# Optimization experiments

Measured on AMD Instinct MI355X. Metric: run time of the kernel, lower is better.

## Reference

```python
import math
import jax, jax.numpy as jnp
from jax import lax

D_MODEL = 1024
BATCH = 4
SEQ = 8192
DEPTH = 4

GRID_W = 64
CTX_LEN = 256
HEAD_DIM = 64
MIX_WIDTH = D_MODEL
N_GROUPS = 4
GROUP_WIDTH = MIX_WIDTH // N_GROUPS
DIFF_HEADS = GROUP_WIDTH // HEAD_DIM
DIFF_QK_DIM = HEAD_DIM // 2
SWA_HEADS = GROUP_WIDTH // HEAD_DIM
SWA_KV_HEADS = 2
SWA_GROUP = SWA_HEADS // SWA_KV_HEADS
SWA_WINDOW = 128
SWA_BLOCK = 128
NA_HEADS = GROUP_WIDTH // HEAD_DIM
NA_ROWS_MAX = 8
NA_COLS = 16
SCONV_CH = GROUP_WIDTH
SCONV_WIDTH = 3
D_FF = 2816
FFN_CONV_WIDTH = 3
Q_BLOCK = 128
ROPE_THETA = 10000.0
EPS = 1e-6
NEG_INF = -1e30

A_Q = DIFF_HEADS * 2 * DIFF_QK_DIM
A_K = A_Q
A_V = DIFF_HEADS * HEAD_DIM
A_COLS = A_Q + A_K + A_V
B_Q = SWA_HEADS * HEAD_DIM
B_KV = SWA_KV_HEADS * HEAD_DIM
B_COLS = B_Q + 2 * B_KV
C_W = NA_HEADS * HEAD_DIM
C_COLS = 3 * C_W
D_COLS = 3 * SCONV_CH
IN_COLS = A_COLS + B_COLS + C_COLS + D_COLS


def rmsnorm(x, w):
    xf = x.astype(jnp.float32)
    y = xf * lax.rsqrt(jnp.mean(xf * xf, axis=-1, keepdims=True) + EPS)
    return (y * w.astype(jnp.float32)).astype(x.dtype)


def modulate(x, shift, scale):
    return x * (1.0 + scale) + shift


def dwconv3(x, w):
    xp = jnp.pad(x, ((0, 0), (1, 1), (0, 0)))
    return xp[:, :-2] * w[0] + xp[:, 1:-1] * w[1] + xp[:, 2:] * w[2]


def axial_rope_angles(n_tokens, dim):
    t = jnp.arange(n_tokens)
    rows = (t // GRID_W).astype(jnp.float32)
    cols = (t % GRID_W).astype(jnp.float32)
    quarter = dim // 4
    freqs = ROPE_THETA ** (-(jnp.arange(quarter, dtype=jnp.float32) / quarter))
    return rows[:, None] * freqs[None], cols[:, None] * freqs[None]


def _rot_half(x, ang):
    cos = jnp.cos(ang).astype(x.dtype)
    sin = jnp.sin(ang).astype(x.dtype)
    x1, x2 = jnp.split(x, 2, axis=-1)
    return jnp.concatenate([x1 * cos - x2 * sin, x2 * cos + x1 * sin], axis=-1)


def apply_axial_rope(x, ang_row, ang_col):
    half = x.shape[-1] // 2
    return jnp.concatenate([_rot_half(x[..., :half], ang_row), _rot_half(x[..., half:], ang_col)], axis=-1)


def merge_heads(o):
    b, h, s, d = o.shape
    return o.transpose(0, 2, 1, 3).reshape(b, s, h * d)


def diff_attention(h_l, h_c, lam_q1, lam_k1, lam_q2, lam_k2, subln_w, layer_idx, ang_row, ang_col, need_ctx):
    f32 = jnp.float32
    lambda_init = 0.8 - 0.6 * math.exp(-0.3 * layer_idx)
    lam = (jnp.exp(jnp.sum(lam_q1.astype(f32) * lam_k1.astype(f32)))
           - jnp.exp(jnp.sum(lam_q2.astype(f32) * lam_k2.astype(f32))) + lambda_init)
    scale = DIFF_QK_DIM ** -0.5

    def qkv(h):
        b, s, _ = h.shape
        q = h[..., :A_Q].reshape(b, s, DIFF_HEADS, 2, DIFF_QK_DIM).transpose(0, 2, 3, 1, 4)
        k = h[..., A_Q:A_Q + A_K].reshape(b, s, DIFF_HEADS, 2, DIFF_QK_DIM).transpose(0, 2, 3, 1, 4)
        v = h[..., A_Q + A_K:].reshape(b, s, DIFF_HEADS, HEAD_DIM).transpose(0, 2, 1, 3)
        return q, k, v

    def attend(q, k, v):
        s = jnp.einsum('bhiqd,bhikd->bhiqk', q, k).astype(f32) * scale
        p = jax.nn.softmax(s, axis=-1)
        w = (p[:, :, 0] - lam * p[:, :, 1]).astype(v.dtype)
        o = jnp.einsum('bhqk,bhkd->bhqd', w, v)
        return rmsnorm(o, subln_w) * (1.0 - lambda_init)

    ql, kl, vl = qkv(h_l)
    qc, kc, vc = qkv(h_c)
    ql = apply_axial_rope(ql, ang_row, ang_col)
    kl = apply_axial_rope(kl, ang_row, ang_col)
    k_all = jnp.concatenate([kl, kc], axis=3)
    v_all = jnp.concatenate([vl, vc], axis=2)
    b, h, _, s, d = ql.shape
    nb = s // Q_BLOCK
    qb = ql.reshape(b, h, 2, nb, Q_BLOCK, d).transpose(3, 0, 1, 2, 4, 5)
    ob = lax.map(lambda q: attend(q, k_all, v_all), qb)
    o_l = merge_heads(ob.transpose(1, 2, 0, 3, 4).reshape(b, h, s, HEAD_DIM))
    o_c = merge_heads(attend(qc, kc, vc)) if need_ctx else None
    return o_l, o_c


def window_gqa(h_l, h_c, sink, ang_row, ang_col, need_ctx):
    f32 = jnp.float32
    scale = HEAD_DIM ** -0.5
    sink_f = sink.astype(f32).reshape(SWA_KV_HEADS, SWA_GROUP)

    def qkv(h):
        b, s, _ = h.shape
        q = h[..., :B_Q].reshape(b, s, SWA_KV_HEADS, SWA_GROUP, HEAD_DIM).transpose(0, 2, 3, 1, 4)
        k = h[..., B_Q:B_Q + B_KV].reshape(b, s, SWA_KV_HEADS, HEAD_DIM).transpose(0, 2, 1, 3)
        v = h[..., B_Q + B_KV:].reshape(b, s, SWA_KV_HEADS, HEAD_DIM).transpose(0, 2, 1, 3)
        return q, k, v

    ql, kl, vl = qkv(h_l)
    qc, kc, vc = qkv(h_c)
    ql = apply_axial_rope(ql, ang_row, ang_col)
    kl = apply_axial_rope(kl, ang_row, ang_col)
    b, _, _, s, d = ql.shape
    n_ctx = kc.shape[2]
    nb = s // SWA_BLOCK
    pad = ((0, 0), (0, 0), (SWA_BLOCK, SWA_BLOCK), (0, 0))
    kp = jnp.pad(kl, pad).reshape(b, SWA_KV_HEADS, nb + 2, SWA_BLOCK, d)
    vp = jnp.pad(vl, pad).reshape(b, SWA_KV_HEADS, nb + 2, SWA_BLOCK, d)
    kband = jnp.concatenate([kp[:, :, 0:nb], kp[:, :, 1:nb + 1], kp[:, :, 2:nb + 2]], axis=3)
    vband = jnp.concatenate([vp[:, :, 0:nb], vp[:, :, 1:nb + 1], vp[:, :, 2:nb + 2]], axis=3)
    qb = ql.reshape(b, SWA_KV_HEADS, SWA_GROUP, nb, SWA_BLOCK, d)
    s_loc = jnp.einsum('bkgnqd,bknjd->bkgnqj', qb, kband).astype(f32) * scale
    blk = jnp.arange(nb)[:, None, None]
    qpos = blk * SWA_BLOCK + jnp.arange(SWA_BLOCK)[None, :, None]
    kpos = blk * SWA_BLOCK - SWA_BLOCK + jnp.arange(3 * SWA_BLOCK)[None, None, :]
    band = (jnp.abs(kpos - qpos) <= SWA_WINDOW) & (kpos >= 0) & (kpos < s)
    s_loc = jnp.where(band, s_loc, NEG_INF)
    s_ctx = jnp.einsum('bkgnqd,bkld->bkgnql', qb, kc).astype(f32) * scale
    s_snk = jnp.broadcast_to(sink_f[None, :, :, None, None, None], s_loc.shape[:-1] + (1,))
    p = jax.nn.softmax(jnp.concatenate([s_loc, s_ctx, s_snk], axis=-1), axis=-1)
    nk = 3 * SWA_BLOCK
    o = (jnp.einsum('bkgnqj,bknjd->bkgnqd', p[..., :nk].astype(vl.dtype), vband)
         + jnp.einsum('bkgnql,bkld->bkgnqd', p[..., nk:nk + n_ctx].astype(vl.dtype), vc))
    o_l = merge_heads(o.reshape(b, SWA_HEADS, s, d))
    o_c = None
    if need_ctx:
        sc = jnp.einsum('bkgqd,bkld->bkgql', qc, kc).astype(f32) * scale
        sc_snk = jnp.broadcast_to(sink_f[None, :, :, None, None], sc.shape[:-1] + (1,))
        pc = jax.nn.softmax(jnp.concatenate([sc, sc_snk], axis=-1), axis=-1)
        oc = jnp.einsum('bkgql,bkld->bkgqd', pc[..., :n_ctx].astype(vc.dtype), vc)
        o_c = merge_heads(oc.reshape(b, SWA_HEADS, n_ctx, d))
    return o_l, o_c


def neighborhood_attention(h_l, h_c, rpb, need_ctx):
    f32 = jnp.float32
    scale = HEAD_DIM ** -0.5

    def qkv(h):
        b, s, _ = h.shape
        q = h[..., :C_W].reshape(b, s, NA_HEADS, HEAD_DIM).transpose(0, 2, 1, 3)
        k = h[..., C_W:2 * C_W].reshape(b, s, NA_HEADS, HEAD_DIM).transpose(0, 2, 1, 3)
        v = h[..., 2 * C_W:].reshape(b, s, NA_HEADS, HEAD_DIM).transpose(0, 2, 1, 3)
        return q, k, v

    ql, kl, vl = qkv(h_l)
    qc, kc, vc = qkv(h_c)
    b, h, s, d = ql.shape
    n_ctx = kc.shape[2]
    rows = s // GRID_W
    kr = min(NA_ROWS_MAX, rows)
    qg = ql.reshape(b, h, rows, GRID_W, d)
    kg = kl.reshape(b, h, rows, GRID_W, d)
    vg = vl.reshape(b, h, rows, GRID_W, d)
    r = jnp.arange(rows)
    row_start = jnp.clip(r - kr // 2, 0, rows - kr)
    key_rows = row_start[:, None] + jnp.arange(kr)[None, :]
    krows = jnp.take(kg, key_rows, axis=2)
    vrows = jnp.take(vg, key_rows, axis=2)
    s_loc = jnp.einsum('bhrqd,bhrjcd->bhrqjc', qg, krows).astype(f32) * scale
    cq = jnp.arange(GRID_W)
    col_start = jnp.clip(cq - NA_COLS // 2, 0, GRID_W - NA_COLS)
    ck = jnp.arange(GRID_W)
    col_mask = (ck[None, :] >= col_start[:, None]) & (ck[None, :] < col_start[:, None] + NA_COLS)
    dr = key_rows - r[:, None]
    dc = jnp.clip(ck[None, :] - cq[:, None], -(NA_COLS - 1), NA_COLS - 1)
    bias = rpb[:, (dr + NA_ROWS_MAX - 1)[:, None, :, None], (dc + NA_COLS - 1)[None, :, None, :]]
    s_loc = jnp.where(col_mask[None, None, None, :, None, :], s_loc + bias[None].astype(f32), NEG_INF)
    s_loc = s_loc.reshape(b, h, rows, GRID_W, kr * GRID_W)
    s_ctx = jnp.einsum('bhrqd,bhld->bhrql', qg, kc).astype(f32) * scale
    p = jax.nn.softmax(jnp.concatenate([s_loc, s_ctx], axis=-1), axis=-1)
    nk = kr * GRID_W
    p_loc = p[..., :nk].reshape(b, h, rows, GRID_W, kr, GRID_W).astype(vl.dtype)
    o = (jnp.einsum('bhrqjc,bhrjcd->bhrqd', p_loc, vrows)
         + jnp.einsum('bhrql,bhld->bhrqd', p[..., nk:].astype(vl.dtype), vc))
    o_l = merge_heads(o.reshape(b, h, s, d))
    o_c = None
    if need_ctx:
        sc = jnp.einsum('bhqd,bhkd->bhqk', qc, kc).astype(f32) * scale
        pc = jax.nn.softmax(sc, axis=-1).astype(vc.dtype)
        o_c = merge_heads(jnp.einsum('bhqk,bhkd->bhqd', pc, vc))
    return o_l, o_c


def short_conv_mixer(h_l, h_c, conv_w, need_ctx):
    def run(h):
        bg = h[..., :SCONV_CH]
        cg = h[..., SCONV_CH:2 * SCONV_CH]
        xi = h[..., 2 * SCONV_CH:]
        return bg * dwconv3(cg * xi, conv_w)
    o_l = run(h_l)
    o_c = run(h_c) if need_ctx else None
    return o_l, o_c


def conv_ffn(h, w_up, conv_w, conv_b, w_down):
    u = dwconv3(h @ w_up, conv_w) + conv_b
    g, v = jnp.split(u, 2, axis=-1)
    return (jax.nn.silu(g) * v) @ w_down


def setup_inputs(seed: int = 0) -> dict:
    key = jax.random.key(seed)
# ... rest of the reference not shown
```

## Files before the change

### kernel.hip

```cpp
#include <hip/hip_runtime.h>
#include <hip/hip_cooperative_groups.h>
#include <cstdio>
#include <cstdint>
namespace cg = cooperative_groups;

#ifndef MK_MULTI
#define MK_MULTI 0
#endif

#ifndef REP_IN
#define REP_IN 1
#endif
#ifndef REP_UP
#define REP_UP 1
#endif
#ifndef REP_A
#define REP_A 1
#endif
#ifndef REP_OD
#define REP_OD 1
#endif
#ifndef REP_P
#define REP_P 1
#endif
#ifndef REP_M
#define REP_M 1
#endif

__device__ __forceinline__ int pg8_ltid() { int t = threadIdx.x; asm volatile("" : "+v"(t)); return t; }
namespace pg8 {
#define PG8_LAS __attribute__((address_space(3)))
typedef unsigned short bf16_t;
typedef short bf16x8 __attribute__((ext_vector_type(8)));
typedef float f32x4 __attribute__((ext_vector_type(4)));
typedef unsigned u32x4 __attribute__((ext_vector_type(4)));
constexpr int BM = 256, BK = 64, HALF = 128, HTB = HALF * BK * 2  , STAGE_BYTES = 8 * HTB, NXCD = 8, WGM = 8;

__host__ __device__ __forceinline__ int lds_byte(int r, int c) { const int st = (r >> 4) * 2 + (c >> 5), rr = r & 15, cc = c & 31, ob = rr * 64 + cc * 2; return st * 1024 + (ob ^ (((ob >> 9) & 1) << 5)); }
__host__ __device__ __forceinline__ void stage_rc(int b, int& R, int& C) { const int st = b / 1024, sb = b % 1024, swz = sb ^ (((sb >> 9) & 1) << 5); R = (st >> 1) * 16 + swz / 64; C = (st & 1) * 32 + (swz % 64) / 2; }
__host__ __device__ __forceinline__ int perm32(int rho) { const int n = rho >> 4, i = rho & 15; return 8 * (i >> 2) + 4 * n + (i & 3); }

struct Unit { int pm, pn; };
struct Gemm { const bf16_t* A; const bf16_t* Bt; int M, N, K; };

struct StaticOrder {
    int nM, nN, nwg, G, c;
    __host__ __device__ void init(int M, int N, int G_, int c_) { nM = M / BM; nN = N / BM; nwg = nM * nN; G = G_; c = c_; }
    __host__ __device__ bool next(int i, Unit& u) const {
        const long L = (long)i * G + c; if (L >= nwg) return false;
        int wgid = (int)L; { const int q = nwg / NXCD, r = nwg % NXCD, xcd = wgid % NXCD, off = wgid / NXCD; wgid = (xcd < r ? xcd * (q + 1) : r * (q + 1) + (xcd - r) * q) + off; }
        const int nig = WGM * nN, gid = wgid / nig, fm = gid * WGM, gsz = (nM - fm) < WGM ? (nM - fm) : WGM;
        u.pm = fm + ((wgid % nig) % gsz); u.pn = (wgid % nig) / gsz; return true;
    }
    __device__ __forceinline__ void a_ready(const Unit&) const {}
    __device__ __forceinline__ void done(const Unit&) const {}
};

__device__ __forceinline__ unsigned cvt_pk_bf16(float lo, float hi) { unsigned r; asm volatile("v_cvt_pk_bf16_f32 %0, %1, %2" : "=v"(r) : "v"(lo), "v"(hi)); return r; }
typedef unsigned u32x2 __attribute__((ext_vector_type(2)));

struct OneUnit {
    Unit u;
    __device__ __forceinline__ bool next(int i, Unit& o) const { if (i != 0) return false; o = u; return true; }
    __device__ __forceinline__ void a_ready(const Unit&) const {}
    __device__ __forceinline__ void done(const Unit&) const {}
};
// ... 49 lines not shown
        const int col0 = u.pn * BM + wc * 32 + 4 * fq;
        f32x4 gv[2][2];
#pragma unroll
        for (int bj = 0; bj < 2; ++bj)
#pragma unroll
            for (int n = 0; n < 2; ++n) gv[bj][n] = *(const f32x4*)(modl + slot * 6144 + goff + col0 + bj * HALF + n * 16);
#pragma unroll
        for (int ai = 0; ai < 2; ++ai)
#pragma unroll
            for (int m = 0; m < 4; ++m) {
                const size_t off = (size_t)(row0 + ai * HALF + m * 16) * 1024 + col0;
#pragma unroll
                for (int bj = 0; bj < 2; ++bj)
#pragma unroll
                    for (int n = 0; n < 2; ++n) {
                        const f32x4 bs = *(const f32x4*)(bp + off + bj * HALF + n * 16);
                        *(f32x4*)(op + off + bj * HALF + n * 16) = bs + gv[bj][n] * acc[ai][bj][m][n];
                    }
                asm volatile("" ::: "memory");
            }
    }
};

struct EpiUpConv {
    static constexpr bool PERM = false, AFTER_DRAIN = true;
    bf16_t* ACT; const float* cw; const float* cb;
    static constexpr int TP = 520;
    __device__ __forceinline__ void fused(f32x4 (&acc)[2][2][4][2], const Unit& u, int wr, int wc, int fr, int fq, PG8_LAS unsigned char* lds, int wid, int lane) const {
#pragma unroll
        for (int ai = 0; ai < 2; ++ai)
#pragma unroll
            for (int m = 0; m < 4; ++m) {
                const int row = ai * HALF + wr * 64 + m * 16 + fr;
#pragma unroll
                for (int bj = 0; bj < 2; ++bj)
#pragma unroll
                    for (int n = 0; n < 2; ++n) {
                        const f32x4 v = acc[ai][bj][m][n]; u32x2 w; w.x = cvt_pk_bf16(v[0], v[1]); w.y = cvt_pk_bf16(v[2], v[3]);
                        *(PG8_LAS u32x2*)(lds + row * TP + (bj * HALF + wc * 32 + n * 16 + 4 * fq) * 2) = w;
                    }
            }
        const int tid = wid * 64 + lane, ch = tid & 15;
        const int gcol = u.pn * 128 + ch * 8;
        float wg[3][8], wv[3][8], bg[8], bv[8];
#pragma unroll
        for (int k = 0; k < 3; ++k) {
// ... 22 lines not shown
                    const PG8_LAS unsigned char* rp = lds + (j - 1 + k) * TP + ch * 16;
                    const u32x2 g0 = *(const PG8_LAS u32x2*)rp, g1 = *(const PG8_LAS u32x2*)(rp + 8);
                    const u32x2 v0 = *(const PG8_LAS u32x2*)(rp + 256), v1 = *(const PG8_LAS u32x2*)(rp + 264);
                    const unsigned gw[4] = {g0.x, g0.y, g1.x, g1.y}, vw[4] = {v0.x, v0.y, v1.x, v1.y};
#pragma unroll
                    for (int e = 0; e < 4; ++e) {
                        g[2 * e] += wg[k][2 * e] * __uint_as_float(gw[e] << 16); g[2 * e + 1] += wg[k][2 * e + 1] * __uint_as_float(gw[e] & 0xffff0000u);
                        v[2 * e] += wv[k][2 * e] * __uint_as_float(vw[e] << 16); v[2 * e + 1] += wv[k][2 * e + 1] * __uint_as_float(vw[e] & 0xffff0000u);
                    }
                }
                float o[8];
#pragma unroll
                for (int e = 0; e < 8; ++e) o[e] = g[e] / (1.f + __expf(-g[e])) * v[e];
                u32x4 w; w.x = cvt_pk_bf16(o[0], o[1]); w.y = cvt_pk_bf16(o[2], o[3]); w.z = cvt_pk_bf16(o[4], o[5]); w.w = cvt_pk_bf16(o[6], o[7]);
                *(u32x4*)(ACT + (size_t)(rowbase + t) * 2816 + gcol) = w;
            }
        }
        asm volatile("s_waitcnt lgkmcnt(0)" ::: "memory"); __builtin_amdgcn_s_barrier(); asm volatile("" ::: "memory");
    }
};
template <class Epi, class Sched, bool ALIGN_EPI = false, bool SP2 = false>
__device__ __forceinline__ void gemm_phase(PG8_LAS unsigned char* lds, const Gemm g, const Sched& S, const Epi& E) {
    const int tid = pg8_ltid(), wid = __builtin_amdgcn_readfirstlane(tid >> 6), lane = tid & 63, wr = wid >> 2, wc = wid & 3, fr = lane & 15, fq = lane >> 4;
    const int K = g.K, nt = K / BK;
    unsigned voffA[2], voffB[2];
#pragma unroll
    for (int i = 0; i < 2; ++i) { int R, C; stage_rc(tid * 16 + i * 8192, R, C); const int Rb = Epi::PERM ? ((R & ~31) + perm32(R & 31)) : R;
        voffA[i] = (unsigned)(R * K + C) * 2u; voffB[i] = (unsigned)(Rb * K + C) * 2u; }
    const size_t kstep = (size_t)(BK * 2);
    const size_t hstep = (size_t)HALF * K * 2;
    const size_t tstep = 2 * hstep;
    const unsigned ldsw = (unsigned)wid * 1024u;
    const int aoff = lds_byte(wr * 64 + fr, fq * 8), boff = lds_byte(wc * 32 + fr, fq * 8);
#define PG8_SA(b, h) (((b) * 2 + (h)) * HTB)
#define PG8_SB(b, h) ((4 + (b) * 2 + (h)) * HTB)
#define PG8_STAGE(bufoff, gbase, voff) do { _Pragma("unroll") for (int _i = 0; _i < 2; ++_i) \
        __builtin_amdgcn_global_load_lds((const unsigned*)((const char*)(gbase) + (voff)[_i]), (PG8_LAS unsigned*)(lds + (bufoff) + ldsw + _i * 8192), 16, 0, 0); } while (0)
#define PG8_LDA(dst, b, h) do { _Pragma("unroll") for (int m = 0; m < 4; ++m) _Pragma("unroll") for (int k = 0; k < 2; ++k) dst[m][k] = *(const PG8_LAS bf16x8*)(lds + PG8_SA(b, h) + aoff + m * 2048 + k * 1024); } while (0)
#define PG8_LDB(dst, b, h) do { _Pragma("unroll") for (int n = 0; n < 2; ++n) _Pragma("unroll") for (int k = 0; k < 2; ++k) dst[n][k] = *(const PG8_LAS bf16x8*)(lds + PG8_SB(b, h) + boff + n * 2048 + k * 1024); } while (0)
#define PG8_MMA(ai, bj, At, Bt) do { __builtin_amdgcn_s_setprio(1); _Pragma("unroll") for (int m = 0; m < 4; ++m) _Pragma("unroll") for (int n = 0; n < 2; ++n) _Pragma("unroll") for (int k = 0; k < 2; ++k) \
        acc[ai][bj][m][n] = __builtin_amdgcn_mfma_f32_16x16x32_bf16(Bt[n][k], At[m][k], acc[ai][bj][m][n], 0, 0, 0); __builtin_amdgcn_s_setprio(0); } while (0)
#define PG8_WAIT_V(n) asm volatile("s_waitcnt vmcnt(" #n ")" ::: "memory")
#define PG8_WAIT_L(n) asm volatile("s_waitcnt lgkmcnt(" #n ")" ::: "memory")
#define PG8_BAR __builtin_amdgcn_s_barrier()
#define PG8_SCHED __builtin_amdgcn_sched_barrier(0)
    Unit cur, nxt; int ui = 0;
    if (!S.next(0, cur)) return;
// ... 214 lines not shown
__device__ __forceinline__ void tileA_swrite(const TileRegs& R, LAS unsigned char* buf, int tid) {
    const int key = tid >> 3, ch = tid & 7;
    *(LAS u32x4*)(buf + key * A_KP + ch * 16) = R.k;
    *(LAS u32x4*)(buf + A_VOFF + key * A_VP + ch * 16) = R.v;
}
__device__ __forceinline__ float max16(const f32x16& s) {
    float a = fmaxf(fmaxf(s[0], s[1]), s[2]), b = fmaxf(fmaxf(s[3], s[4]), s[5]), c = fmaxf(fmaxf(s[6], s[7]), s[8]), d = fmaxf(fmaxf(s[9], s[10]), s[11]);
    a = fmaxf(fmaxf(a, s[12]), s[13]); b = fmaxf(fmaxf(b, s[14]), s[15]);
    return fmaxf(fmaxf(a, b), fmaxf(c, d));
}
__device__ __forceinline__ float expsum16(f32x16& s) {
    float a = 0.f, b = 0.f, c = 0.f, d = 0.f;
#pragma unroll
    for (int r = 0; r < 16; r += 4) {
        s[r] = __builtin_amdgcn_exp2f(s[r]); s[r + 1] = __builtin_amdgcn_exp2f(s[r + 1]); s[r + 2] = __builtin_amdgcn_exp2f(s[r + 2]); s[r + 3] = __builtin_amdgcn_exp2f(s[r + 3]);
        a += s[r]; b += s[r + 1]; c += s[r + 2]; d += s[r + 3];
    }
    return (a + b) + (c + d);
}
__device__ __forceinline__ bf16x8 packp(const f32x16& s, int sk) {
    u32x4 pw; pw.x = pkbf(s[8 * sk + 0], s[8 * sk + 1]); pw.y = pkbf(s[8 * sk + 2], s[8 * sk + 3]); pw.z = pkbf(s[8 * sk + 4], s[8 * sk + 5]); pw.w = pkbf(s[8 * sk + 6], s[8 * sk + 7]);
    return __builtin_bit_cast(bf16x8, pw);
}
struct AState { float mref, l; bool have; };
__device__ __forceinline__ void slowA(f32x16 (&S)[2], float mxc, AState& st, f32x16 (&O)[2], bool first) {
    const bool trig = first ? (__any((mxc > ATHR) || (mxc < -ATHR)) != 0) : (__any(mxc - st.mref > ATHR) != 0);
    if (trig) {
        const float dl = first ? mxc : fmaxf(mxc - st.mref, 0.f);
        const float alpha = __builtin_amdgcn_exp2f(-dl);
        st.mref += dl; st.l *= alpha; st.have = true;
#pragma unroll
        for (int r = 0; r < 16; ++r) { O[0][r] *= alpha; O[1][r] *= alpha; }
    }
    if (st.have) {
#pragma unroll
        for (int r = 0; r < 16; ++r) { S[0][r] -= st.mref; S[1][r] -= st.mref; }
    }
}
template <bool CTXQ>
__device__ __forceinline__ void unit_A(LAS unsigned char* lds, const bf16_t* H, bf16_t* Ob, int b, int h, int qb, float lam, float ofac, const float* subw) {
    const int tid = pg8_ltid(), lane = tid & 63, r32 = lane & 31, hh = lane >> 5, wid = tid >> 6;
    const int qrow = CTXQ ? (ML + b * CTXL + wid * 32 + r32) : (b * SEQ + qb * 256 + wid * 32 + r32);
    const int qcol = h * 64, kcol = 256 + h * 64, vcol = 512 + h * 64;
    const int NT = CTXQ ? 4 : 132;
    f32x16 O1[2], O2[2];
#pragma unroll
    for (int r = 0; r < 16; ++r) { O1[0][r] = 0.f; O1[1][r] = 0.f; O2[0][r] = 0.f; O2[1][r] = 0.f; }
    AState st1{0.f, 0.f, false}, st2{0.f, 0.f, false};
    const int voff = A_VOFF + (4 * hh + ((lane & 15) >> 2)) * A_VP + (((lane >> 4) & 1) * 16 + (lane & 3) * 4) * 2;
    const int krow0 = CTXQ ? (ML + b * CTXL) : (b * SEQ);
    LAS unsigned char* qs = lds + 2 * A_BUF + (wid * 32 + r32) * A_KP + hh * 16;
    TileRegs R;
    __syncthreads();
#pragma unroll
    for (int ks = 0; ks < 4; ++ks) *(LAS bf16x8*)(qs + ks * 32) = *(const bf16x8*)(H + (size_t)qrow * INC + qcol + 16 * ks + 8 * hh);
    tile_gload(R, H, krow0, kcol, vcol, tid);
    tileA_swrite(R, lds, tid);
    tile_gload(R, H, krow0 + 64, kcol, vcol, tid);
    __syncthreads();
    for (int t = 0; t < NT; ++t) {
        LAS unsigned char* cur = lds + (t & 1) * A_BUF;
        if (t + 1 < NT) tileA_swrite(R, lds + ((t + 1) & 1) * A_BUF, tid);
        f32x16 S1[2], S2[2];
        {
            const bf16x8 q0 = *(const LAS bf16x8*)(qs), q1 = *(const LAS bf16x8*)(qs + 32), q2 = *(const LAS bf16x8*)(qs + 64), q3 = *(const LAS bf16x8*)(qs + 96);
            const f32x16 z = {0.f, 0.f, 0.f, 0.f, 0.f, 0.f, 0.f, 0.f, 0.f, 0.f, 0.f, 0.f, 0.f, 0.f, 0.f, 0.f};
#pragma unroll
            for (int kb = 0; kb < 2; ++kb) {
                const LAS unsigned char* kp = cur + (kb * 32 + r32) * A_KP + hh * 16;
                const bf16x8 k0 = *(const LAS bf16x8*)(kp), k1 = *(const LAS bf16x8*)(kp + 32), k2 = *(const LAS bf16x8*)(kp + 64), k3 = *(const LAS bf16x8*)(kp + 96);
                S1[kb] = __builtin_amdgcn_mfma_f32_32x32x16_bf16(k0, q0, z, 0, 0, 0);
                S2[kb] = __builtin_amdgcn_mfma_f32_32x32x16_bf16(k2, q2, z, 0, 0, 0);
                S1[kb] = __builtin_amdgcn_mfma_f32_32x32x16_bf16(k1, q1, S1[kb], 0, 0, 0);
                S2[kb] = __builtin_amdgcn_mfma_f32_32x32x16_bf16(k3, q3, S2[kb], 0, 0, 0);
            }
        }
        const float mx1 = xhalf_max(fmaxf(max16(S1[0]), max16(S1[1]))), mx2 = xhalf_max(fmaxf(max16(S2[0]), max16(S2[1])));
        const bool first = (t == 0);
        const bool quiet = first ? (__any((fabsf(mx1) > ATHR) || (fabsf(mx2) > ATHR)) == 0) : (__any((mx1 - st1.mref > ATHR) || (mx2 - st2.mref > ATHR)) == 0);
        if (__builtin_expect(!(quiet && !st1.have && !st2.have), 0)) { slowA(S1, mx1, st1, O1, first); slowA(S2, mx2, st2, O2, first); }
        if (t + 2 < NT) { const int tn = t + 2; const int krow = CTXQ ? (krow0 + 64 * tn) : (tn < 128 ? b * SEQ + 64 * tn : ML + b * CTXL + 64 * (tn - 128)); tile_gload(R, H, krow, kcol, vcol, tid); }
#pragma unroll
        for (int kb = 0; kb < 2; ++kb) {
            st1.l += expsum16(S1[kb]); st2.l += expsum16(S2[kb]);
#pragma unroll
            for (int sk = 0; sk < 2; ++sk) {
                const bf16x8 p1 = packp(S1[kb], sk), p2 = packp(S2[kb], sk);
#pragma unroll
                for (int dvb = 0; dvb < 2; ++dvb) {
                    const LAS unsigned char* a = cur + voff + (kb * 32 + 16 * sk) * A_VP + dvb * 64;
                    const s16x4 lo = vtr(a), hi = vtr(a + 8 * A_VP);
                    const bf16x8 vf = {lo[0], lo[1], lo[2], lo[3], hi[0], hi[1], hi[2], hi[3]};
                    O1[dvb] = __builtin_amdgcn_mfma_f32_32x32x16_bf16(vf, p1, O1[dvb], 0, 0, 0);
                    O2[dvb] = __builtin_amdgcn_mfma_f32_32x32x16_bf16(vf, p2, O2[dvb], 0, 0, 0);
                }
            }
        }
        __syncthreads();
    }
    const float l1 = xhalf_sum(st1.l), l2 = xhalf_sum(st2.l);
    const float i1 = 1.f / l1, i2 = lam / l2;
    float ss = 0.f;
#pragma unroll
    for (int dvb = 0; dvb < 2; ++dvb)
#pragma unroll
        for (int r = 0; r < 16; ++r) { const float o = O1[dvb][r] * i1 - O2[dvb][r] * i2; O1[dvb][r] = o; ss += o * o; }
    ss = xhalf_sum(ss);
    const float rn = rsqrtf(ss * (1.f / 64.f) + 1e-6f) * ofac;
#pragma unroll
    for (int dvb = 0; dvb < 2; ++dvb)
#pragma unroll
        for (int g = 0; g < 4; ++g) {
            const f32x4 w = *(const f32x4*)(subw + dvb * 32 + 8 * g + 4 * hh);
#pragma unroll
            for (int e = 0; e < 4; ++e) O1[dvb][4 * g + e] *= rn * w[e];
        }
    store_o(O1, Ob + (size_t)qrow * DM + h * 64, hh);
}

template <int MODE> __device__ __forceinline__ int tile_row_f(int t, int b, int lo, int nloc) {
    if (MODE == 1) return (t < nloc) ? (b * SEQ + 64 * (lo + t)) : (ML + b * CTXL + 64 * (t - nloc));
    if (MODE == 2) return (t < 4) ? (ML + b * CTXL + 64 * t) : (b * SEQ + 64 * (lo + t - 4));
    return ML + b * CTXL + 64 * t;
}
// ... 86 lines not shown
    for (int i = 0; i < 32; ++i) { const int kk = 2 * i + (lane >> 5); scr[kk * 33 + (lane & 31)] = W[(size_t)(k0 + kk) * N + n0 + (lane & 31)]; }
    asm volatile("s_waitcnt lgkmcnt(0)" ::: "memory");
    const int c = lane & 7;
#pragma unroll
    for (int j = 0; j < 4; ++j) {
        const int n = (lane >> 3) + 8 * j; const LAS float* s = scr + (8 * c) * 33 + n;
        u32x4 o; o.x = pkbf(s[0 * 33], s[1 * 33]); o.y = pkbf(s[2 * 33], s[3 * 33]); o.z = pkbf(s[4 * 33], s[5 * 33]); o.w = pkbf(s[6 * 33], s[7 * 33]);
        *(u32x4*)(WT + (size_t)wrow_map(type, n0 + n) * K + k0 + 8 * c) = o;
    }
    asm volatile("s_waitcnt lgkmcnt(0)" ::: "memory");
}

__device__ __forceinline__ void sincos_f(float x, float& c, float& s) {
    const float k = rintf(x * 0.636619772f);
    float r = fmaf(-k, 1.57079625129699707031f, x); r = fmaf(-k, 7.54978941586159635335e-08f, r);
    const float r2 = r * r;
    const float sr = r * (1.f + r2 * (-1.f / 6 + r2 * (1.f / 120 + r2 * (-1.f / 5040 + r2 * (1.f / 362880)))));
    const float cr = 1.f + r2 * (-0.5f + r2 * (1.f / 24 + r2 * (-1.f / 720 + r2 * (1.f / 40320 + r2 * (-1.f / 3628800)))));
    const int q = ((int)k) & 3;
    s = (q == 0) ? sr : (q == 1) ? cr : (q == 2) ? -sr : -cr;
    c = (q == 0) ? cr : (q == 1) ? -sr : (q == 2) ? -cr : sr;
}

__device__ __forceinline__ void norm_mod_row(const float* src, const float* nw, const float* sh, const float* sc, bf16_t* dst, int lane) {
    u32x2* o8 = (u32x2*)dst + lane;
    if (src == nullptr) {
#pragma unroll
        for (int j = 0; j < 4; ++j) o8[64 * j] = (u32x2){0u, 0u};
        return;
    }
    const f32x4* xr = (const f32x4*)src + lane;
    f32x4 v[4]; float s = 0.f;
#pragma unroll
    for (int j = 0; j < 4; ++j) { v[j] = xr[64 * j]; s += (v[j][0] * v[j][0] + v[j][1] * v[j][1]) + (v[j][2] * v[j][2] + v[j][3] * v[j][3]); }
    const float rstd = rsqrtf(wave_sum(s, lane) * (1.f / 1024.f) + 1e-6f);
#pragma unroll
    for (int j = 0; j < 4; ++j) {
        const int k = 4 * (64 * j + lane);
        const f32x4 w = *(const f32x4*)(nw + k), a = *(const f32x4*)(sc + k), d = *(const f32x4*)(sh + k);
        f32x4 y;
#pragma unroll
        for (int e = 0; e < 4; ++e) y[e] = (v[j][e] * rstd * w[e]) * (1.f + a[e]) + d[e];
        u32x2 p; p.x = pkbf(y[0], y[1]); p.y = pkbf(y[2], y[3]);
        o8[64 * j] = p;
    }
}

#define XB_TMO      128
#define XB_XCNT(j)  (256  + 64 * (j))
#define XB_XSUB(j)  (1280 + 64 * (j))
#define XB_XGEN(j)  (2304 + 64 * (j))
#define XB_TOP      3328
#define XB_TOPGEN   3392
#define XCD_BAR_WORDS 3456
#define XB_SPIN_CAP (1u << 18)

__device__ __forceinline__ unsigned xb_ld(unsigned* p)              { return __hip_atomic_load(p, __ATOMIC_RELAXED, __HIP_MEMORY_SCOPE_AGENT); }
// ... 57 lines not shown

struct Args { const float* in[23]; float* out; unsigned char* ws; int ph_lo, ph_hi, coop, pad; };
typedef const __attribute__((address_space(4))) Args* KArgs;
__device__ __forceinline__ KArgs kargs() { KArgs p = (KArgs)__builtin_amdgcn_kernarg_segment_ptr(); asm volatile("" : "+s"(p)); return p; }
constexpr int N_PHASES = 2 + 7 * DEPTH + 1;

__global__ void __launch_bounds__(512, 2) fwd_kernel(Args a) {
    extern __shared__ __attribute__((aligned(16))) unsigned char lds_raw[];
    LAS unsigned char* lds = (LAS unsigned char*)lds_raw;
    volatile LAS unsigned* bar_st = (volatile LAS unsigned*)(lds + RING_BYTES + 64);
    if (threadIdx.x < 2) bar_st[threadIdx.x] = 0u;
    __syncthreads();
    if (kargs()->coop) (void)xcd_barrier_post((unsigned*)kargs()->ws, bar_st);
    const int ph_lo = kargs()->ph_lo, ph_hi = kargs()->ph_hi;
    for (int ph = ph_lo; ph < ph_hi; ++ph) {
        KArgs ka = kargs();
        const int tid = pg8_ltid(), lane = tid & 63, wave = __builtin_amdgcn_readfirstlane(tid >> 6);
        int G = gridDim.x, bx = blockIdx.x; asm volatile("" : "+s"(G), "+s"(bx));
        const int vcu = (G % 8 == 0) ? (bx % 8) * (G / 8) + bx / 8 : bx;
        const int gw = vcu * 8 + wave, NGW = G * 8;
        unsigned char* ws = ka->ws;
        float* MOD = (float*)(ws + WS_MOD); float* MODP = (float*)(ws + WS_MODP);
        float* tabA = (float*)(ws + WS_TAB); float* tabB = tabA + 128 * 8 * 2;
        float* XC = (float*)(ws + WS_XC);
        bf16_t* XN = (bf16_t*)(ws + WS_XN); bf16_t* Ob = (bf16_t*)(ws + WS_O); bf16_t* Hb = (bf16_t*)(ws + WS_H); bf16_t* ACT = Hb;
        float* XL = ka->out;
        if (ph == 0) {
          for (int rep = 0; rep < REP_P; ++rep) {
            const float* w_mod = ka->in[6]; const float* c_in = ka->in[1]; const float* cctx_in = ka->in[3];
            for (int it = gw; it < 1536; it += NGW) {
                const int ks = it & 15, cgp = (it >> 4) % 24, l = it / 384;
                const int n0 = cgp * 256 + lane * 4;
                f32x4 acc[5];
#pragma unroll
                for (int s = 0; s < 5; ++s) acc[s] = (f32x4){0.f, 0.f, 0.f, 0.f};
                const float* wp = w_mod + ((size_t)l * 1024 + ks * 64) * 6144 + n0;
                for (int kk = 0; kk < 64; ++kk) {
                    const int k = ks * 64 + kk;
                    const f32x4 w = *(const f32x4*)(wp + (size_t)kk * 6144);
#pragma unroll
                    for (int s = 0; s < 4; ++s) acc[s] += silu_f(c_in[s * 1024 + k]) * w;
                    acc[4] += silu_f(cctx_in[k]) * w;
                }
#pragma unroll
                for (int s = 0; s < 5; ++s) *(f32x4*)(MODP + ((size_t)(ks * 4 + l) * 5 + s) * 6144 + n0) = acc[s];
            }
            LAS float* scr = (LAS float*)(lds + wave * 16384);
// ... 21 lines not shown
                const int l = idx / 30720, n = idx % 6144;
                float s = b_mod[l * 6144 + n];
#pragma unroll
                for (int ks = 0; ks < 16; ++ks) s += MODP[(size_t)ks * 122880 + idx];
                MOD[idx] = s;
            }
        } else if (ph == N_PHASES - 1) {
            const float* fw = ka->in[22];
            for (int m = gw; m < ML; m += NGW) {
                f32x4* xr = (f32x4*)(XL + (size_t)m * DM) + lane;
                f32x4 v[4]; float s = 0.f;
#pragma unroll
                for (int j = 0; j < 4; ++j) { v[j] = xr[64 * j]; s += (v[j][0] * v[j][0] + v[j][1] * v[j][1]) + (v[j][2] * v[j][2] + v[j][3] * v[j][3]); }
                const float rstd = rsqrtf(wave_sum(s, lane) * (1.f / 1024.f) + 1e-6f);
#pragma unroll
                for (int j = 0; j < 4; ++j) { const f32x4 w = *(const f32x4*)(fw + 4 * (64 * j + lane)); xr[64 * j] = v[j] * rstd * w; }
            }
        } else {
            const int l = (ph - 2) / 7, k = (ph - 2) % 7;
            const bool need_ctx = l < DEPTH - 1;
            const float* modl = MOD + (size_t)l * 5 * 6144;
            unsigned char* wl = ws + WS_W + (size_t)l * W_LAYER;
            const float* srcL = (l == 0) ? ka->in[0] : XL;
            const float* srcC = (l == 0) ? ka->in[2] : XC;
            if (k == 0) {
                const float* nw = ka->in[4] + l * 1024;
                for (int rep = 0; rep < REP_M; ++rep) for (int m = gw; m < MT; m += NGW) {
                    const bool lat = m < ML; const int slot = lat ? (m >> 13) : 4;
                    const float* src = lat ? (srcL + (size_t)m * DM) : (srcC + (size_t)(m - ML) * DM);
                    norm_mod_row(src, nw, modl + slot * 6144, modl + slot * 6144 + 1024, XN + (size_t)m * DM, lane);
                }
            } else if (k == 1) {
                pg8::Gemm g{XN, (const bf16_t*)wl, MT, INC, DM}; pg8::StaticOrder S; S.init(MT, INC, G, bx);
                pg8::EpiInProj E{Hb, tabA, tabB};
#ifndef DIS_IN
                for (int rep = 0; rep < REP_IN; ++rep) pg8::gemm_phase<pg8::EpiInProj, pg8::StaticOrder, true, true>(lds, g, S, E);
#endif
            } else if (k == 2) {
                float lam, ofac;
                {
                    float d1 = 0.f, d2 = 0.f;
                    for (int i = 0; i < 32; ++i) { d1 += ka->in[10][l * 32 + i] * ka->in[11][l * 32 + i]; d2 += ka->in[12][l * 32 + i] * ka->in[13][l * 32 + i]; }
                    const float li = 0.8f - 0.6f * expf(-0.3f * (float)l);
                    lam = expf(d1) - expf(d2) + li; ofac = 1.f - li;
                }
                const float* subw = ka->in[14] + l * 64; const float* sink_l = ka->in[15] + l * 4; const float* rpb_l = ka->in[16] + (size_t)l * 4 * 465;
#ifndef DIS_A
                for (int rep = 0; rep < REP_A; ++rep) for (int u = vcu; u < 512; u += G) att::unit_A<false>(lds, Hb, Ob, u >> 7, (u >> 5) & 3, u & 31, lam, ofac, subw);
#endif
#ifndef DIS_B
                for (int rep = 0; rep < REP_M; ++rep) for (int u = vcu; u < 512; u += G) att::unit_BC<1>(lds, Hb, Ob, u >> 7, (u >> 6) & 1, u & 63, sink_l, rpb_l);
#endif
#ifndef DIS_C
                for (int rep = 0; rep < REP_M; ++rep) for (int u = vcu; u < 512; u += G) att::unit_BC<2>(lds, Hb, Ob, u >> 7, (u >> 5) & 3, u & 31, sink_l, rpb_l);
#endif
#ifndef DIS_CTX
// ... 18 lines not shown
                        if (t > 0) { cg0 = *(const u32x4*)(hp - INC + 256); xi0 = *(const u32x4*)(hp - INC + 512); }
                        if (t < len - 1) { cg2 = *(const u32x4*)(hp + INC + 256); xi2 = *(const u32x4*)(hp + INC + 512); }
                        float w0[8], w1[8], w2[8];
#pragma unroll
                        for (int e = 0; e < 8; ++e) { w0[e] = cwl[c0 + e]; w1[e] = cwl[256 + c0 + e]; w2[e] = cwl[512 + c0 + e]; }
                        u32x4 ow;
#pragma unroll
                        for (int e = 0; e < 4; ++e) {
                            const float ylo = w0[2 * e] * bflo(cg0[e]) * bflo(xi0[e]) + w1[2 * e] * bflo(cg1[e]) * bflo(xi1[e]) + w2[2 * e] * bflo(cg2[e]) * bflo(xi2[e]);
                            const float yhi = w0[2 * e + 1] * bfhi(cg0[e]) * bfhi(xi0[e]) + w1[2 * e + 1] * bfhi(cg1[e]) * bfhi(xi1[e]) + w2[2 * e + 1] * bfhi(cg2[e]) * bfhi(xi2[e]);
                            ow[e] = pkbf(bflo(bg[e]) * ylo, bfhi(bg[e]) * yhi);
                        }
                        *(u32x4*)(Ob + (size_t)row * DM + 768 + c0) = ow;
                    }
                }
                __syncthreads();
            } else if (k == 4) {
                const float* nw = ka->in[5] + l * 1024;
                const int nrows = (need_ctx ? NMX_ALL : NMX_L) * 256;
                for (int rep = 0; rep < REP_M; ++rep) for (int e = gw; e < nrows; e += NGW) {
                    const int pm = e >> 8, j = e & 255;
                    int t, slot; const float* base; int len;
                    if (pm < NMX_L) { const int s = pm / 33, ti = pm - s * 33; t = 254 * ti - 1 + j; len = SEQ; slot = s; base = XL + (size_t)s * SEQ * DM; }
                    else { const int q = pm - NMX_L; const int s = q >> 1, ti = q & 1; t = 254 * ti - 1 + j; len = CTXL; slot = 4; base = XC + (size_t)s * CTXL * DM; }
                    const float* src = (t >= 0 && t < len) ? (base + (size_t)t * DM) : nullptr;
                    norm_mod_row(src, nw, modl + slot * 6144 + 3072, modl + slot * 6144 + 4096, XN + (size_t)e * DM, lane);
                }
            } else if (k == 5) {
                const int nM = need_ctx ? NMX_ALL : NMX_L;
                pg8::Gemm g{XN, (const bf16_t*)(wl + W_UP_OFF), nM * 256, UPC, DM}; pg8::StaticOrder S; S.init(nM * 256, UPC, G, bx);
                pg8::EpiUpConv E{ACT, ka->in[19] + (size_t)l * 3 * UPC, ka->in[20] + (size_t)l * UPC};
                pg8::OneUnit one;
#ifndef DIS_UP
                for (int rep = 0; rep < REP_UP; ++rep) for (int i = 0; S.next(i, one.u); ++i) pg8::gemm_phase<pg8::EpiUpConv, pg8::OneUnit, false, true>(lds, g, one, E);
#endif
            } else {
                const int M = need_ctx ? MT : ML; const bool isout = (k == 3);
                pg8::Gemm g{isout ? (const bf16_t*)Ob : (const bf16_t*)ACT, (const bf16_t*)(wl + (isout ? W_OUT_OFF : W_DN_OFF)), M, DM, isout ? DM : DFF}; pg8::StaticOrder S; S.init(M, DM, G, bx);
                pg8::EpiRes E{isout ? srcL : (const float*)XL, isout ? srcC : (const float*)XC, XL, XC, modl, isout ? 2048 : 5120};
#ifndef DIS_OUT
#if REP_OD > 1
                { pg8::EpiRes E2 = E; E2.outL = isout ? (float*)Hb : (float*)XN; E2.outC = E2.outL + (size_t)ML * DM; pg8::gemm_phase<pg8::EpiRes, pg8::StaticOrder, true, true>(lds, g, S, E2); }
#endif
                pg8::gemm_phase<pg8::EpiRes, pg8::StaticOrder, true, true>(lds, g, S, E);
#endif
            }
        }
        if (ph + 1 < ph_hi && kargs()->coop) {
            if (ph == 0) cg::this_grid().sync();
            else { XcdBarrier b; b.bar = (unsigned*)kargs()->ws; b.x = xb_xcc_id(); b.st = bar_st; xcd_barrier(b); }
        }
    }
}

extern "C" void kernel_launch(void* const* d_in, const int* in_sizes, int n_in, void* d_out, int out_size, void* d_ws, size_t ws_size, hipStream_t stream) {
    static int grid = 0;
    if (grid == 0) {
        if (n_in != 23 || out_size != ML * DM || ws_size < WS_END) { fprintf(stderr, "kernel_launch: unexpected shapes (n_in %d out %d ws %zu need %zu)\n", n_in, out_size, ws_size, (size_t)WS_END); grid = -1; return; }
        int dev = 0, cus = 0, per_cu = 0;
        if (hipGetDevice(&dev) != hipSuccess || hipDeviceGetAttribute(&cus, hipDeviceAttributeMultiprocessorCount, dev) != hipSuccess) { grid = -1; return; }
        if (hipFuncSetAttribute((const void*)fwd_kernel, hipFuncAttributeMaxDynamicSharedMemorySize, LDS_BYTES) != hipSuccess) { fprintf(stderr, "kernel_launch: hipFuncSetAttribute failed\n"); grid = -1; return; }
        if (hipOccupancyMaxActiveBlocksPerMultiprocessor(&per_cu, (const void*)fwd_kernel, 512, LDS_BYTES) != hipSuccess || per_cu < 1) fprintf(stderr, "kernel_launch: occupancy query says %d\n", per_cu);
        (void)hipGetLastError();
        grid = cus;
    }
    if (grid < 0) return;
    Args a{};
    for (int i = 0; i < 23; ++i) a.in[i] = (const float*)d_in[i];
// ... 15 lines not shown
```

Baseline: 7.624 ms.

## Split-K context GEMMs into slabs and compute softmax denominators via MFMA

Result: faster. 7.427 ms (-2.6%).

```diff
diff --git a/kernel.hip b/kernel.hip
--- a/kernel.hip
+++ b/kernel.hip
@@ -41,7 +41,7 @@
 __host__ __device__ __forceinline__ int perm32(int rho) { const int n = rho >> 4, i = rho & 15; return 8 * (i >> 2) + 4 * n + (i & 3); }
 
 struct Unit { int pm, pn; };
-struct Gemm { const bf16_t* A; const bf16_t* Bt; int M, N, K; };
+struct Gemm { const bf16_t* A; const bf16_t* Bt; int M, N, K, ldk; };
 
 struct StaticOrder {
     int nM, nN, nwg, G, c;
@@ -137,6 +137,25 @@
     }
 };
 
+struct EpiSlab {
+    static constexpr bool PERM = false, AFTER_DRAIN = false;
+    float* slab; const float* gate;
+    __device__ __forceinline__ void operator()(const f32x4 (&acc)[2][2][4][2], const Unit& u, int wr, int wc, int fr, int fq) const {
+        const int row0 = u.pm * BM + wr * 64 + fr, col0 = u.pn * BM + wc * 32 + 4 * fq;
+#pragma unroll
+        for (int bj = 0; bj < 2; ++bj)
+#pragma unroll
+            for (int n = 0; n < 2; ++n) {
+                const f32x4 gv = *(const f32x4*)(gate + col0 + bj * HALF + n * 16);
+#pragma unroll
+                for (int ai = 0; ai < 2; ++ai)
+#pragma unroll
+                    for (int m = 0; m < 4; ++m)
+                        *(f32x4*)(slab + (size_t)(row0 + ai * HALF + m * 16) * 1024 + col0 + bj * HALF + n * 16) = gv * acc[ai][bj][m][n];
+            }
+    }
+};
+
 struct EpiUpConv {
     static constexpr bool PERM = false, AFTER_DRAIN = true;
     bf16_t* ACT; const float* cw; const float* cb;
@@ -205,7 +224,7 @@
 template <class Epi, class Sched, bool ALIGN_EPI = false, bool SP2 = false>
 __device__ __forceinline__ void gemm_phase(PG8_LAS unsigned char* lds, const Gemm g, const Sched& S, const Epi& E) {
     const int tid = pg8_ltid(), wid = __builtin_amdgcn_readfirstlane(tid >> 6), lane = tid & 63, wr = wid >> 2, wc = wid & 3, fr = lane & 15, fq = lane >> 4;
-    const int K = g.K, nt = K / BK;
+    const int K = g.ldk, nt = g.K / BK;
     unsigned voffA[2], voffB[2];
 #pragma unroll
     for (int i = 0; i < 2; ++i) { int R, C; stage_rc(tid * 16 + i * 8192, R, C); const int Rb = Epi::PERM ? ((R & ~31) + perm32(R & 31)) : R;
@@ -466,31 +485,22 @@
     u32x4 pw; pw.x = pkbf(s[8 * sk + 0], s[8 * sk + 1]); pw.y = pkbf(s[8 * sk + 2], s[8 * sk + 3]); pw.z = pkbf(s[8 * sk + 4], s[8 * sk + 5]); pw.w = pkbf(s[8 * sk + 6], s[8 * sk + 7]);
     return __builtin_bit_cast(bf16x8, pw);
 }
-struct AState { float mref, l; bool have; };
-__device__ __forceinline__ void slowA(f32x16 (&S)[2], float mxc, AState& st, f32x16 (&O)[2], bool first) {
-    const bool trig = first ? (__any((mxc > ATHR) || (mxc < -ATHR)) != 0) : (__any(mxc - st.mref > ATHR) != 0);
-    if (trig) {
-        const float dl = first ? mxc : fmaxf(mxc - st.mref, 0.f);
-        const float alpha = __builtin_amdgcn_exp2f(-dl);
-        st.mref += dl; st.l *= alpha; st.have = true;
-#pragma unroll
-        for (int r = 0; r < 16; ++r) { O[0][r] *= alpha; O[1][r] *= alpha; }
-    }
-    if (st.have) {
-#pragma unroll
-        for (int r = 0; r < 16; ++r) { S[0][r] -= st.mref; S[1][r] -= st.mref; }
-    }
-}
+__device__ __forceinline__ void exp16(f32x16& s) {
+#pragma unroll
+    for (int r = 0; r < 16; ++r) s[r] = __builtin_amdgcn_exp2f(s[r]);
+}
+constexpr float AREF = 20.f, AGUARD = 60.f;
 template <bool CTXQ>
 __device__ __forceinline__ void unit_A(LAS unsigned char* lds, const bf16_t* H, bf16_t* Ob, int b, int h, int qb, float lam, float ofac, const float* subw) {
     const int tid = pg8_ltid(), lane = tid & 63, r32 = lane & 31, hh = lane >> 5, wid = tid >> 6;
     const int qrow = CTXQ ? (ML + b * CTXL + wid * 32 + r32) : (b * SEQ + qb * 256 + wid * 32 + r32);
     const int qcol = h * 64, kcol = 256 + h * 64, vcol = 512 + h * 64;
     const int NT = CTXQ ? 4 : 132;
-    f32x16 O1[2], O2[2];
-#pragma unroll
-    for (int r = 0; r < 16; ++r) { O1[0][r] = 0.f; O1[1][r] = 0.f; O2[0][r] = 0.f; O2[1][r] = 0.f; }
-    AState st1{0.f, 0.f, false}, st2{0.f, 0.f, false};
+    f32x16 O1[2], O2[2], L1, L2;
+#pragma unroll
+    for (int r = 0; r < 16; ++r) { O1[0][r] = 0.f; O1[1][r] = 0.f; O2[0][r] = 0.f; O2[1][r] = 0.f; L1[r] = 0.f; L2[r] = 0.f; }
+    float mref1 = 0.f, mref2 = 0.f; bool have = false;
+    const bf16x8 ones = {0x3F80, 0x3F80, 0x3F80, 0x3F80, 0x3F80, 0x3F80, 0x3F80, 0x3F80};
     const int voff = A_VOFF + (4 * hh + ((lane & 15) >> 2)) * A_VP + (((lane >> 4) & 1) * 16 + (lane & 3) * 4) * 2;
     const int krow0 = CTXQ ? (ML + b * CTXL) : (b * SEQ);
     LAS unsigned char* qs = lds + 2 * A_BUF + (wid * 32 + r32) * A_KP + hh * 16;
@@ -505,6 +515,12 @@
     for (int t = 0; t < NT; ++t) {
         LAS unsigned char* cur = lds + (t & 1) * A_BUF;
         if (t + 1 < NT) tileA_swrite(R, lds + ((t + 1) & 1) * A_BUF, tid);
+        if (__builtin_expect(__any((L1[0] > 1.152921504606846976e18f) || (L2[0] > 1.152921504606846976e18f)) != 0, 0)) {
+            const float sc = 8.673617379884035e-19f;
+#pragma unroll
+            for (int r = 0; r < 16; ++r) { O1[0][r] *= sc; O1[1][r] *= sc; O2[0][r] *= sc; O2[1][r] *= sc; L1[r] *= sc; L2[r] *= sc; }
+            mref1 += AGUARD; mref2 += AGUARD; have = true;
+        }
         f32x16 S1[2], S2[2];
         {
             const bf16x8 q0 = *(const LAS bf16x8*)(qs), q1 = *(const LAS bf16x8*)(qs + 32), q2 = *(const LAS bf16x8*)(qs + 64), q3 = *(const LAS bf16x8*)(qs + 96);
@@ -519,17 +535,23 @@
                 S2[kb] = __builtin_amdgcn_mfma_f32_32x32x16_bf16(k3, q3, S2[kb], 0, 0, 0);
             }
         }
-        const float mx1 = xhalf_max(fmaxf(max16(S1[0]), max16(S1[1]))), mx2 = xhalf_max(fmaxf(max16(S2[0]), max16(S2[1])));
-        const bool first = (t == 0);
-        const bool quiet = first ? (__any((fabsf(mx1) > ATHR) || (fabsf(mx2) > ATHR)) == 0) : (__any((mx1 - st1.mref > ATHR) || (mx2 - st2.mref > ATHR)) == 0);
-        if (__builtin_expect(!(quiet && !st1.have && !st2.have), 0)) { slowA(S1, mx1, st1, O1, first); slowA(S2, mx2, st2, O2, first); }
+        if (t == 0) {
+            const float mx1 = xhalf_max(fmaxf(max16(S1[0]), max16(S1[1]))), mx2 = xhalf_max(fmaxf(max16(S2[0]), max16(S2[1])));
+            if (__any((fabsf(mx1) > AREF) || (fabsf(mx2) > AREF)) != 0) { mref1 = mx1; mref2 = mx2; have = true; }
+        }
+        if (__builtin_expect(have, 0)) {
+#pragma unroll
+            for (int r = 0; r < 16; ++r) { S1[0][r] -= mref1; S1[1][r] -= mref1; S2[0][r] -= mref2; S2[1][r] -= mref2; }
+        }
         if (t + 2 < NT) { const int tn = t + 2; const int krow = CTXQ ? (krow0 + 64 * tn) : (tn < 128 ? b * SEQ + 64 * tn : ML + b * CTXL + 64 * (tn - 128)); tile_gload(R, H, krow, kcol, vcol, tid); }
 #pragma unroll
         for (int kb = 0; kb < 2; ++kb) {
-            st1.l += expsum16(S1[kb]); st2.l += expsum16(S2[kb]);
+            exp16(S1[kb]); exp16(S2[kb]);
 #pragma unroll
             for (int sk = 0; sk < 2; ++sk) {
                 const bf16x8 p1 = packp(S1[kb], sk), p2 = packp(S2[kb], sk);
+                L1 = __builtin_amdgcn_mfma_f32_32x32x16_bf16(ones, p1, L1, 0, 0, 0);
+                L2 = __builtin_amdgcn_mfma_f32_32x32x16_bf16(ones, p2, L2, 0, 0, 0);
 #pragma unroll
                 for (int dvb = 0; dvb < 2; ++dvb) {
                     const LAS unsigned char* a = cur + voff + (kb * 32 + 16 * sk) * A_VP + dvb * 64;
@@ -542,8 +564,7 @@
         }
         __syncthreads();
     }
-    const float l1 = xhalf_sum(st1.l), l2 = xhalf_sum(st2.l);
-    const float i1 = 1.f / l1, i2 = lam / l2;
+    const float i1 = 1.f / L1[0], i2 = lam / L2[0];
     float ss = 0.f;
 #pragma unroll
     for (int dvb = 0; dvb < 2; ++dvb)
@@ -676,7 +697,7 @@
     c = (q == 0) ? cr : (q == 1) ? -sr : (q == 2) ? -cr : sr;
 }
 
-__device__ __forceinline__ void norm_mod_row(const float* src, const float* nw, const float* sh, const float* sc, bf16_t* dst, int lane) {
+__device__ __forceinline__ void norm_mod_row(const float* src, const float* nw, const float* sh, const float* sc, bf16_t* dst, int lane, const float* slab = nullptr, int nslab = 0, float* xout = nullptr) {
     u32x2* o8 = (u32x2*)dst + lane;
     if (src == nullptr) {
 #pragma unroll
@@ -686,7 +707,18 @@
     const f32x4* xr = (const f32x4*)src + lane;
     f32x4 v[4]; float s = 0.f;
 #pragma unroll
-    for (int j = 0; j < 4; ++j) { v[j] = xr[64 * j]; s += (v[j][0] * v[j][0] + v[j][1] * v[j][1]) + (v[j][2] * v[j][2] + v[j][3] * v[j][3]); }
+    for (int j = 0; j < 4; ++j) v[j] = xr[64 * j];
+    for (int p = 0; p < nslab; ++p) {
+        const f32x4* sr = (const f32x4*)(slab + (size_t)p * 1024 * 1024) + lane;
+#pragma unroll
+        for (int j = 0; j < 4; ++j) v[j] += sr[64 * j];
+    }
+    if (xout != nullptr) {
+#pragma unroll
+        for (int j = 0; j < 4; ++j) ((f32x4*)xout + lane)[64 * j] = v[j];
+    }
+#pragma unroll
+    for (int j = 0; j < 4; ++j) s += (v[j][0] * v[j][0] + v[j][1] * v[j][1]) + (v[j][2] * v[j][2] + v[j][3] * v[j][3]);
     const float rstd = rsqrtf(wave_sum(s, lane) * (1.f / 1024.f) + 1e-6f);
 #pragma unroll
     for (int j = 0; j < 4; ++j) {
@@ -790,7 +822,7 @@
         unsigned char* ws = ka->ws;
         float* MOD = (float*)(ws + WS_MOD); float* MODP = (float*)(ws + WS_MODP);
         float* tabA = (float*)(ws + WS_TAB); float* tabB = tabA + 128 * 8 * 2;
-        float* XC = (float*)(ws + WS_XC);
+        float* XCA = (float*)(ws + WS_XC); float* XCB = (float*)(ws + WS_MODP);
         bf16_t* XN = (bf16_t*)(ws + WS_XN); bf16_t* Ob = (bf16_t*)(ws + WS_O); bf16_t* Hb = (bf16_t*)(ws + WS_H); bf16_t* ACT = Hb;
         float* XL = ka->out;
         if (ph == 0) {
@@ -858,16 +890,19 @@
             const float* modl = MOD + (size_t)l * 5 * 6144;
             unsigned char* wl = ws + WS_W + (size_t)l * W_LAYER;
             const float* srcL = (l == 0) ? ka->in[0] : XL;
-            const float* srcC = (l == 0) ? ka->in[2] : XC;
             if (k == 0) {
                 const float* nw = ka->in[4] + l * 1024;
                 for (int rep = 0; rep < REP_M; ++rep) for (int m = gw; m < MT; m += NGW) {
                     const bool lat = m < ML; const int slot = lat ? (m >> 13) : 4;
-                    const float* src = lat ? (srcL + (size_t)m * DM) : (srcC + (size_t)(m - ML) * DM);
-                    norm_mod_row(src, nw, modl + slot * 6144, modl + slot * 6144 + 1024, XN + (size_t)m * DM, lane);
+                    if (lat) norm_mod_row(srcL + (size_t)m * DM, nw, modl + slot * 6144, modl + slot * 6144 + 1024, XN + (size_t)m * DM, lane);
+                    else {
+                        const size_t ro = (size_t)(m - ML) * DM;
+                        norm_mod_row((l == 0 ? ka->in[2] : (const float*)XCB) + ro, nw, modl + slot * 6144, modl + slot * 6144 + 1024, XN + (size_t)m * DM, lane,
+                                     (const float*)Ob + ro, (l == 0) ? 0 : 11, XCA + ro);
+                    }
                 }
             } else if (k == 1) {
-                pg8::Gemm g{XN, (const bf16_t*)wl, MT, INC, DM}; pg8::StaticOrder S; S.init(MT, INC, G, bx);
+                pg8::Gemm g{XN, (const bf16_t*)wl, MT, INC, DM, DM}; pg8::StaticOrder S; S.init(MT, INC, G, bx);
                 pg8::EpiInProj E{Hb, tabA, tabB};
 #ifndef DIS_IN
                 for (int rep = 0; rep < REP_IN; ++rep) pg8::gemm_phase<pg8::EpiInProj, pg8::StaticOrder, true, true>(lds, g, S, E);
@@ -932,28 +967,46 @@
                     const int pm = e >> 8, j = e & 255;
                     int t, slot; const float* base; int len;
                     if (pm < NMX_L) { const int s = pm / 33, ti = pm - s * 33; t = 254 * ti - 1 + j; len = SEQ; slot = s; base = XL + (size_t)s * SEQ * DM; }
-                    else { const int q = pm - NMX_L; const int s = q >> 1, ti = q & 1; t = 254 * ti - 1 + j; len = CTXL; slot = 4; base = XC + (size_t)s * CTXL * DM; }
-                    const float* src = (t >= 0 && t < len) ? (base + (size_t)t * DM) : nullptr;
-                    norm_mod_row(src, nw, modl + slot * 6144 + 3072, modl + slot * 6144 + 4096, XN + (size_t)e * DM, lane);
+                    else { const int q = pm - NMX_L; const int s = q >> 1, ti = q & 1; t = 254 * ti - 1 + j; len = CTXL; slot = 4; base = XCA + (size_t)s * CTXL * DM; }
+                    const bool ok = (t >= 0 && t < len);
+                    const float* src = ok ? (base + (size_t)t * DM) : nullptr;
+                    if (pm < NMX_L || !ok) norm_mod_row(src, nw, modl + slot * 6144 + 3072, modl + slot * 6144 + 4096, XN + (size_t)e * DM, lane);
+                    else {
+                        const size_t ro = (size_t)(src - XCA);
+                        norm_mod_row(src, nw, modl + slot * 6144 + 3072, modl + slot * 6144 + 4096, XN + (size_t)e * DM, lane, (const float*)Hb + ro, 4, XCB + ro);
+                    }
                 }
             } else if (k == 5) {
                 const int nM = need_ctx ? NMX_ALL : NMX_L;
-                pg8::Gemm g{XN, (const bf16_t*)(wl + W_UP_OFF), nM * 256, UPC, DM}; pg8::StaticOrder S; S.init(nM * 256, UPC, G, bx);
+                pg8::Gemm g{XN, (const bf16_t*)(wl + W_UP_OFF), nM * 256, UPC, DM, DM}; pg8::StaticOrder S; S.init(nM * 256, UPC, G, bx);
                 pg8::EpiUpConv E{ACT, ka->in[19] + (size_t)l * 3 * UPC, ka->in[20] + (size_t)l * UPC};
                 pg8::OneUnit one;
 #ifndef DIS_UP
                 for (int rep = 0; rep < REP_UP; ++rep) for (int i = 0; S.next(i, one.u); ++i) pg8::gemm_phase<pg8::EpiUpConv, pg8::OneUnit, false, true>(lds, g, one, E);
 #endif
             } else {
-                const int M = need_ctx ? MT : ML; const bool isout = (k == 3);
-                pg8::Gemm g{isout ? (const bf16_t*)Ob : (const bf16_t*)ACT, (const bf16_t*)(wl + (isout ? W_OUT_OFF : W_DN_OFF)), M, DM, isout ? DM : DFF}; pg8::StaticOrder S; S.init(M, DM, G, bx);
-                pg8::EpiRes E{isout ? srcL : (const float*)XL, isout ? srcC : (const float*)XC, XL, XC, modl, isout ? 2048 : 5120};
+                const bool isout = (k == 3); const int KK = isout ? DM : DFF;
+                const bf16_t* Ap = isout ? (const bf16_t*)Ob : (const bf16_t*)ACT; const bf16_t* Bp = (const bf16_t*)(wl + (isout ? W_OUT_OFF : W_DN_OFF));
+                {
+                    pg8::Gemm g{Ap, Bp, ML, DM, KK, KK}; pg8::StaticOrder S; S.init(ML, DM, G, bx);
+                    pg8::EpiRes E{isout ? srcL : (const float*)XL, nullptr, XL, nullptr, modl, isout ? 2048 : 5120};
 #ifndef DIS_OUT
 #if REP_OD > 1
-                { pg8::EpiRes E2 = E; E2.outL = isout ? (float*)Hb : (float*)XN; E2.outC = E2.outL + (size_t)ML * DM; pg8::gemm_phase<pg8::EpiRes, pg8::StaticOrder, true, true>(lds, g, S, E2); }
-#endif
-                pg8::gemm_phase<pg8::EpiRes, pg8::StaticOrder, true, true>(lds, g, S, E);
-#endif
+                    { pg8::EpiRes E2 = E; E2.outL = isout ? (float*)Hb : (float*)XN; pg8::gemm_phase<pg8::EpiRes, pg8::StaticOrder, true, true>(lds, g, S, E2); }
+#endif
+                    pg8::gemm_phase<pg8::EpiRes, pg8::StaticOrder, true, true>(lds, g, S, E);
+#endif
+                }
+                if (need_ctx) {
+                    const int P = isout ? 4 : 11, klen = KK / P;
+                    for (int su = bx; su < 16 * P; su += G) {
+                        const int tile = su / P, part = su - tile * P;
+                        pg8::Gemm gs{Ap + (size_t)ML * KK + part * klen, Bp + part * klen, MC, DM, klen, KK};
+                        pg8::OneUnit one; one.u.pm = tile >> 2; one.u.pn = tile & 3;
+                        pg8::EpiSlab EA{(isout ? (float*)Hb : (float*)Ob) + (size_t)part * 1024 * 1024, modl + 4 * 6144 + (isout ? 2048 : 5120)};
+                        pg8::gemm_phase<pg8::EpiSlab, pg8::OneUnit, false, true>(lds, gs, one, EA);
+                    }
+                }
             }
         }
         if (ph + 1 < ph_hi && kargs()->coop) {
```
